# Kernel optimization log

Measured on AMD Instinct MI355X. Metric: run time of the kernel, lower is better.

Reference implementation:

```python
import math
import jax, jax.numpy as jnp
from jax import lax

D_MODEL = 1024
BATCH = 8
SEQ = 2048
DEPTH = 2

CTX_LEN = 256
GRID_W = 64
D_MIX = D_MODEL
NA_HEAD_DIM = 64
NA_WIDTH = 3 * D_MIX // 8
NA_HEADS = NA_WIDTH // NA_HEAD_DIM
WIN_ROWS = 8
WIN_COLS = 16
MLA_V_DIM = 64
MLA_WIDTH = 3 * D_MIX // 8
MLA_HEADS = MLA_WIDTH // MLA_V_DIM
MLA_NOPE = 64
MLA_ROPE = 32
MLA_QK = MLA_NOPE + MLA_ROPE
Q_LORA = 3 * D_MODEL // 8
KV_LORA = D_MODEL // 4
S5_WIDTH = D_MIX - NA_WIDTH - MLA_WIDTH
S5_GROUP = 16
S5_GROUPS = S5_WIDTH // S5_GROUP
S5_STATE = 64
DT_MIN = 0.001
DT_MAX = 0.1
D_FF = 2816
ROPE_THETA = 10000.0
EPS = 1e-6
Q_BLOCK = 128
N_MOD = 9
NEG_INF = -1e30
IN_SIZES = (NA_WIDTH, NA_WIDTH, NA_WIDTH, Q_LORA, KV_LORA, MLA_ROPE, S5_WIDTH)
IN_COLS = 3 * NA_WIDTH + Q_LORA + KV_LORA + MLA_ROPE + S5_WIDTH


def rms_norm(x, g):
    x32 = x.astype(jnp.float32)
    y = x32 * lax.rsqrt(jnp.mean(x32 * x32, axis=-1, keepdims=True) + EPS)
    return (y * g.astype(jnp.float32)).astype(x.dtype)


def modulate(x, g, shift, scale):
    return rms_norm(x, g) * (1 + scale) + shift


def swiglu(x, w_gu, w_down):
    gate, up = jnp.split(x @ w_gu, 2, axis=-1)
    return (jax.nn.silu(gate) * up) @ w_down


def split_cols(z):
    parts, off = [], 0
    for s in IN_SIZES:
        parts.append(z[..., off:off + s])
        off += s
    return parts


def attend(q, k, v, scale):
    s = jnp.einsum('bqhd,bkhd->bhqk', q, k).astype(jnp.float32) * scale
    p = jax.nn.softmax(s, axis=-1).astype(v.dtype)
    return jnp.einsum('bhqk,bkhd->bqhd', p, v)


def attend_joint(q, k1, v1, k2, v2, scale):
    s = jnp.concatenate([jnp.einsum('bqhd,bkhd->bhqk', q, k1),
                         jnp.einsum('bqhd,bkhd->bhqk', q, k2)], axis=-1).astype(jnp.float32) * scale
    p = jax.nn.softmax(s, axis=-1).astype(v1.dtype)
    n1 = k1.shape[1]
    return (jnp.einsum('bhqk,bkhd->bqhd', p[..., :n1], v1)
            + jnp.einsum('bhqk,bkhd->bqhd', p[..., n1:], v2))


def blocked_joint_attention(q, k, v, kc, vc, scale):
    B, N, H, d = q.shape
    nb = N // Q_BLOCK
    qb = q.reshape(B, nb, Q_BLOCK, H, d).transpose(1, 0, 2, 3, 4)
    ob = lax.map(lambda qi: attend_joint(qi, k, v, kc, vc, scale), qb)
    return ob.transpose(1, 0, 2, 3, 4).reshape(B, N, H * v.shape[-1])


def rope_2d(x, row, col):
    half = x.shape[-1] // 2
    quarter = half // 2
    inv = ROPE_THETA ** (-jnp.arange(quarter, dtype=jnp.float32) / quarter)

    def rot(y, pos):
        ang = pos[:, None] * inv
        cos = jnp.cos(ang)[:, None, :].astype(y.dtype)
        sin = jnp.sin(ang)[:, None, :].astype(y.dtype)
        y1, y2 = y[..., :quarter], y[..., quarter:]
        return jnp.concatenate([y1 * cos - y2 * sin, y2 * cos + y1 * sin], axis=-1)

    return jnp.concatenate([rot(x[..., :half], row), rot(x[..., half:], col)], axis=-1)


def rope_tail(x, row, col):
    return jnp.concatenate([x[..., :MLA_NOPE], rope_2d(x[..., MLA_NOPE:], row, col)], axis=-1)


def na_attention(q, k, v, kc, vc, rpb):
    B, N, H, hd = q.shape
    rows = N // GRID_W
    kh = min(WIN_ROWS, rows)
    r = jnp.arange(rows)
    row_start = jnp.clip(r - kh // 2, 0, rows - kh)
    key_rows = row_start[:, None] + jnp.arange(kh)[None, :]
    qg = q.reshape(B, rows, GRID_W, H, hd)
    kg = k.reshape(B, rows, GRID_W, H, hd)[:, key_rows].reshape(B, rows, kh * GRID_W, H, hd)
    vg = v.reshape(B, rows, GRID_W, H, hd)[:, key_rows].reshape(B, rows, kh * GRID_W, H, hd)
    cq = jnp.arange(GRID_W)
    col_start = jnp.clip(cq - WIN_COLS // 2, 0, GRID_W - WIN_COLS)
    kcol = jnp.tile(jnp.arange(GRID_W), kh)
    in_win = (kcol[None, :] >= col_start[:, None]) & (kcol[None, :] < col_start[:, None] + WIN_COLS)
    d_row = jnp.repeat(key_rows - r[:, None], GRID_W, axis=1)
    d_col = jnp.clip(kcol[None, :] - cq[:, None], -(WIN_COLS - 1), WIN_COLS - 1)
    bias = rpb[:, d_row[:, None, :] + WIN_ROWS - 1, d_col[None, :, :] + WIN_COLS - 1]
    scale = hd ** -0.5
    s_win = jnp.einsum('brqhd,brkhd->bhrqk', qg, kg).astype(jnp.float32) * scale + bias[None].astype(jnp.float32)
    s_win = jnp.where(in_win[None, None, None], s_win, NEG_INF)
    s_ctx = jnp.einsum('brqhd,bkhd->bhrqk', qg, kc).astype(jnp.float32) * scale
    p = jax.nn.softmax(jnp.concatenate([s_win, s_ctx], axis=-1), axis=-1).astype(v.dtype)
    kw = kh * GRID_W
    out = (jnp.einsum('bhrqk,brkhd->brqhd', p[..., :kw], vg)
           + jnp.einsum('bhrqk,bkhd->brqhd', p[..., kw:], vc))
    return out.reshape(B, N, H * hd)


def mla_queries(cq, g_cq, w_uq, g_q):
    B, N, _ = cq.shape
    q = (rms_norm(cq, g_cq) @ w_uq).reshape(B, N, MLA_HEADS, MLA_QK)
    return rms_norm(q, g_q)


def mla_keys_values(ckv, kr, g_ckv, w_ukv, g_k):
    B, N, _ = ckv.shape
    kv = (rms_norm(ckv, g_ckv) @ w_ukv).reshape(B, N, MLA_HEADS, MLA_NOPE + MLA_V_DIM)
    k_nope, v = kv[..., :MLA_NOPE], kv[..., MLA_NOPE:]
    k_rope = jnp.broadcast_to(kr[:, :, None, :], (B, N, MLA_HEADS, MLA_ROPE))
    k = rms_norm(jnp.concatenate([k_nope, k_rope], axis=-1), g_k)
    return k, v


def s5_discretize(lam_re, lam_im, log_dt, b_re, b_im):
    lam = lam_re.astype(jnp.float32) + 1j * lam_im.astype(jnp.float32)
    dt = jnp.exp(log_dt.astype(jnp.float32))[:, None]
    lam_bar = jnp.exp(lam * dt)
    b = b_re.astype(jnp.float32) + 1j * b_im.astype(jnp.float32)
    b_bar = ((lam_bar - 1) / lam)[..., None] * b
    return lam_bar, b_bar


def _scan_op(e1, e2):
    a1, b1 = e1
    a2, b2 = e2
    return a1 * a2, a2 * b1 + b2


def linear_scan(lam_bar, bu, h0, reverse):
    if h0 is not None:
        first = -1 if reverse else 0
        bu = bu.at[:, first].add(lam_bar * h0)
    a = jnp.broadcast_to(lam_bar, bu.shape)
    _, h = lax.associative_scan(_scan_op, (a, bu), axis=1, reverse=reverse)
    return h


def s5_mixer(ux, uc, need_ctx_out, lam_re, lam_im, log_dt, b_re, b_im, c_re, c_im, d_skip, w_glu, b_glu):
    B, N, _ = ux.shape
    L = uc.shape[1]
    uxg = ux.reshape(B, N, S5_GROUPS, S5_GROUP).astype(jnp.complex64)
    ucg = uc.reshape(B, L, S5_GROUPS, S5_GROUP).astype(jnp.complex64)
    ys_x, ys_c = [], []
    for d in range(2):
        reverse = d == 1
        lam_bar, b_bar = s5_discretize(lam_re[d], lam_im[d], log_dt[d], b_re[d], b_im[d])
        c_mat = c_re[d].astype(jnp.float32) + 1j * c_im[d].astype(jnp.float32)
        h_c = linear_scan(lam_bar, jnp.einsum('blgm,gpm->blgp', ucg, b_bar), None, reverse)
        h_last = h_c[:, 0] if reverse else h_c[:, -1]
        h_x = linear_scan(lam_bar, jnp.einsum('bngm,gpm->bngp', uxg, b_bar), h_last, reverse)
        ys_x.append(jnp.einsum('bngp,gmp->bngm', h_x, c_mat).real)
        if need_ctx_out:
            ys_c.append(jnp.einsum('blgp,gmp->blgm', h_c, c_mat).real)

    def readout(ys, u):
        y = (ys[0] + ys[1]).reshape(u.shape).astype(u.dtype) + d_skip * u
        a, g = jnp.split(jax.nn.gelu(y) @ w_glu + b_glu, 2, axis=-1)
        return a * jax.nn.sigmoid(g)

    ox = readout(ys_x, ux)
    oc = readout(ys_c, uc) if need_ctx_out else None
    return ox, oc


def token_mixers(zx, zc, need_ctx_out, row, col, na_qk_g, na_rpb, mla_cq_g, mla_ckv_g, mla_w_uq,
                 mla_w_ukv, mla_qk_g, s5_lam_re, s5_lam_im, s5_log_dt, s5_b_re, s5_b_im, s5_c_re,
                 s5_c_im, s5_d, s5_w_glu, s5_b_glu):
    B, N, _ = zx.shape
    L = zc.shape[1]
    qa_x, ka_x, va_x, cq_x, ckv_x, kr_x, u_x = split_cols(zx)
    qa_c, ka_c, va_c, cq_c, ckv_c, kr_c, u_c = split_cols(zc)

    def heads(t):
        return t.reshape(t.shape[0], t.shape[1], NA_HEADS, NA_HEAD_DIM)

    ka_ch = rms_norm(heads(ka_c), na_qk_g[1])
    va_ch = heads(va_c)
    a_x = na_attention(rms_norm(heads(qa_x), na_qk_g[0]), rms_norm(heads(ka_x), na_qk_g[1]),
                       heads(va_x), ka_ch, va_ch, na_rpb)
    kb_c, vb_c = mla_keys_values(ckv_c, kr_c, mla_ckv_g, mla_w_ukv, mla_qk_g[1])
    kb_x, vb_x = mla_keys_values(ckv_x, kr_x, mla_ckv_g, mla_w_ukv, mla_qk_g[1])
    qb_x = rope_tail(mla_queries(cq_x, mla_cq_g, mla_w_uq, mla_qk_g[0]), row, col)
    kb_x = rope_tail(kb_x, row, col)
    b_x = blocked_joint_attention(qb_x, kb_x, vb_x, kb_c, vb_c, MLA_QK ** -0.5)
    s_x, s_c = s5_mixer(u_x, u_c, need_ctx_out, s5_lam_re, s5_lam_im, s5_log_dt, s5_b_re, s5_b_im,
                        s5_c_re, s5_c_im, s5_d, s5_w_glu, s5_b_glu)
    ox = jnp.concatenate([a_x, b_x, s_x], axis=-1)
    if not need_ctx_out:
        return ox, None
    a_c = attend(rms_norm(heads(qa_c), na_qk_g[0]), ka_ch, va_ch, NA_HEAD_DIM ** -0.5).reshape(B, L, NA_WIDTH)
    qb_c = mla_queries(cq_c, mla_cq_g, mla_w_uq, mla_qk_g[0])
    b_c = attend(qb_c, kb_c, vb_c, MLA_QK ** -0.5).reshape(B, L, MLA_WIDTH)
    oc = jnp.concatenate([a_c, b_c, s_c], axis=-1)
    return ox, oc


def setup_inputs(seed: int = 0) -> dict:
    key = jax.random.key(seed)
    keys = jax.random.split(key, 32)
    ctr = [0]
    f32 = jnp.float32

    def nk():
        ctr[0] += 1
        return keys[ctr[0] - 1]

    def nrm(shape, std):
        return std * jax.random.normal(nk(), shape, f32)

    def gain(shape):
        return 1.0 + 0.02 * jax.random.normal(nk(), shape, f32)

    G, P, M = S5_GROUPS, S5_STATE, S5_GROUP
    lam_im_base = jnp.broadcast_to(math.pi * jnp.arange(P, dtype=f32), (DEPTH, 2, G, P))
    return {
        "x": nrm((BATCH, SEQ, D_MODEL), 1.0),
# ... rest of the reference not shown
```

## Files before the change

### kernel.hip

```cpp
#include <hip/hip_runtime.h>
#include <hip/hip_cooperative_groups.h>
#include <cstdio>
namespace cg = cooperative_groups;

#define LAS __attribute__((address_space(3)))
#define DI __device__ __forceinline__
typedef unsigned short bf16_t;
typedef short bf16x8 __attribute__((ext_vector_type(8)));
typedef short s16x4 __attribute__((ext_vector_type(4)));
typedef float f32x2 __attribute__((ext_vector_type(2)));
typedef float f32x4 __attribute__((ext_vector_type(4)));
typedef float f32x16 __attribute__((ext_vector_type(16)));
typedef unsigned u32x2 __attribute__((ext_vector_type(2)));
typedef unsigned u32x4 __attribute__((ext_vector_type(4)));
typedef __bf16 bf2_t __attribute__((ext_vector_type(2)));

constexpr int DM = 1024, NB = 8, SEQ = 2048, CTXL = 256;
constexpr int TX = NB * SEQ, TC = NB * CTXL, TT = TX + TC;
constexpr int DFF = 2816, NZ = 1792;
constexpr int ZQA = 0, ZKA = 384, ZCQ = 768, ZCKV = 1152, ZKR = 1408, ZU = 1440;
constexpr float EPSN = 1e-6f, LOG2E = 1.4426950408889634f;
constexpr int NCH = 36;

constexpr size_t SZ_WGU = (size_t)4 * 5632 * 1024 * 2, SZ_WDN = (size_t)4 * 1024 * 2816 * 2, SZ_WIN = (size_t)2 * NZ * 1024 * 2;
// ... 606 lines not shown
        float acc[8];
#pragma unroll
        for (int i = 0; i < 8; ++i) acc[i] = 0.f;
        for (int p = 0; p < 64; ++p) {
            const f32x2 c = cc[m * 64 + p], b = bb[p * 16 + mp];
            const float cbr = c.x * b.x - c.y * b.y, cbi = c.x * b.y + c.y * b.x;
#pragma unroll
            for (int i = 0; i < 8; ++i) { const f32x2 w = pw[(j0 + 2 * i) * 64 + p]; acc[i] += cbr * w.x - cbi * w.y; }
        }
#pragma unroll
        for (int i = 0; i < 8; ++i) T[((j0 + 2 * i) * 16 + m) * 16 + mp] = acc[i];
    }
    __syncthreads();
    bf16_t* Km = (bf16_t*)(ws + OFF_S5K) + (size_t)ldg * 65536;
    for (int ch = tid; ch < 8192; ch += 512) {
        const int row = ch >> 5, c0 = (ch & 31) * 8, t = row >> 4, m = row & 15, sx = c0 >> 4, mp0 = c0 & 15;
        const int lag = d == 0 ? t - sx : sx - t; float v[8];
#pragma unroll
        for (int i = 0; i < 8; ++i) v[i] = lag >= 0 ? T[(lag * 16 + m) * 16 + mp0 + i] : 0.f;
        *(u32x4*)(Km + (size_t)row * 256 + c0) = pack8(v);
    }
    bf16_t* Em = (bf16_t*)(ws + OFF_S5E) + (size_t)ldg * 32768;
    for (int ch = tid; ch < 4096; ch += 512) {
        const int row = ch >> 5, c0 = (ch & 31) * 8, p = row >> 1, c = row & 1, sx = c0 >> 4, mp0 = c0 & 15;
        const f32x2 w = pw[(d == 0 ? 15 - sx : sx) * 64 + p]; float v[8];
#pragma unroll
        for (int i = 0; i < 8; ++i) { const f32x2 b = bb[p * 16 + mp0 + i]; v[i] = c ? (w.x * b.y + w.y * b.x) : (w.x * b.x - w.y * b.y); }
        *(u32x4*)(Em + (size_t)row * 256 + c0) = pack8(v);
    }
    bf16_t* Fm = (bf16_t*)(ws + OFF_S5F) + (size_t)ldg * 32768;
    for (int ch = tid; ch < 4096; ch += 512) {
        const int row = ch >> 4, c0 = (ch & 15) * 8, t = row >> 4, m = row & 15, p0 = c0 >> 1; float v[8];
#pragma unroll
        for (int i = 0; i < 4; ++i) { const f32x2 w = pw[(d == 0 ? t + 1 : 16 - t) * 64 + p0 + i], c = cc[m * 64 + p0 + i];
            v[2 * i] = c.x * w.x - c.y * w.y; v[2 * i + 1] = -(c.x * w.y + c.y * w.x); }
        *(u32x4*)(Fm + (size_t)row * 128 + c0) = pack8(v);
    }
    __syncthreads();
}
DI void phase_s5_s1(const Params& P, int l) {
    const int tid_ = otid(); const int lane = tid_ & 63, fr = lane & 15, fq = lane >> 4, gw = (tid_ >> 6) * (int)gridDim.x + obid(), NGW = gridDim.x * 8;
    const bf16_t* z = (const bf16_t*)(ows(P) + OFF_Z);
    float* se = (float*)(ows(P) + OFF_SE);
    for (int it = gw; it < 2304; it += NGW) {
        const int cb = it % 72, gd = it / 72, d = gd & 1, g = gd >> 1, b = cb / 9, cc = 16 * (cb % 9) + fr;
        const bf16_t* Em = (const bf16_t*)(ows(P) + OFF_S5E) + (size_t)((l * 2 + d) * 16 + g) * 32768;
        bf16x8 uf[8];
#pragma unroll
        for (int ks = 0; ks < 8; ++ks) uf[ks] = *(const bf16x8*)(z + (size_t)s5_tok_row(b, cc, 2 * ks + (fq >> 1)) * NZ + ZU + 16 * g + 8 * (fq & 1));
        float* so = se + ((size_t)(((b * 16 + g) * 2 + d) * 144 + cc)) * 128 + 4 * fq;
#pragma unroll
        for (int rb = 0; rb < 8; ++rb) {
            bf16x8 a[8];
#pragma unroll
            for (int ks = 0; ks < 8; ++ks) a[ks] = *(const bf16x8*)(Em + (size_t)(rb * 16 + fr) * 256 + 32 * ks + 8 * fq);
            __builtin_amdgcn_sched_barrier(0);
            f32x4 acc = {0.f, 0.f, 0.f, 0.f};
#pragma unroll
            for (int ks = 0; ks < 8; ++ks) acc = __builtin_amdgcn_mfma_f32_16x16x32_bf16(a[ks], uf[ks], acc, 0, 0, 0);
            *(f32x4*)(so + 16 * rb) = acc;
            __builtin_amdgcn_sched_barrier(0);
        }
    }
}
DI void phase_s5_s2(const Params& P, int l, LAS unsigned char* lds) {
    const int tid_ = otid(); const int lane = tid_ & 63, wave = __builtin_amdgcn_readfirstlane(tid_ >> 6);
    const float* se = (const float*)(ows(P) + OFF_SE); bf16_t* hs = (bf16_t*)(ows(P) + OFF_SH);
    LAS f32x2* seg = (LAS f32x2*)lds;
    for (int line = obid(); line < 256; line += (int)gridDim.x) {
        const int d = line & 1, g = (line >> 1) & 15;
        const f32x2 lam = ((const f32x2*)(ows(P) + OFF_S5L16))[((l * 2 + d) * 16 + g) * 64 + lane];
        const float* sl = se + (size_t)line * 144 * 128 + 2 * lane; bf16_t* hl = hs + (size_t)line * 144 * 128 + 2 * lane;
        f32x2 ev[18];
#pragma unroll
        for (int i = 0; i < 18; ++i) { const int j = wave * 18 + i; const int cc = d == 0 ? j : (j < 16 ? 15 - j : 159 - j); ev[i] = *(const f32x2*)(sl + cc * 128); }
        float br = 0.f, bi = 0.f, ar = 1.f, ai = 0.f;
#pragma unroll
        for (int i = 0; i < 18; ++i) {
            const float nr = lam.x * br - lam.y * bi + ev[i].x, ni = lam.x * bi + lam.y * br + ev[i].y; br = nr; bi = ni;
            const float tr = lam.x * ar - lam.y * ai, ti = lam.x * ai + lam.y * ar; ar = tr; ai = ti;
        }
        seg[wave * 64 + lane] = (f32x2){br, bi};
        __syncthreads();
        float hr = 0.f, hi = 0.f;
        for (int sgi = 0; sgi < wave; ++sgi) { const f32x2 b2 = seg[sgi * 64 + lane]; const float nr = ar * hr - ai * hi + b2.x, ni = ar * hi + ai * hr + b2.y; hr = nr; hi = ni; }
#pragma unroll
        for (int i = 0; i < 18; ++i) {
            const int j = wave * 18 + i; const int cc = d == 0 ? j : (j < 16 ? 15 - j : 159 - j);
            *(unsigned*)(hl + cc * 128) = pk2(hr, hi);
            const float nr = lam.x * hr - lam.y * hi + ev[i].x, ni = lam.x * hi + lam.y * hr + ev[i].y; hr = nr; hi = ni;
        }
        __syncthreads();
    }
}
DI void phase_s5_s3(const Params& P, int l) {
    const int tid_ = otid(); const int lane = tid_ & 63, fr = lane & 15, fq = lane >> 4, gw = (tid_ >> 6) * (int)gridDim.x + obid(), NGW = gridDim.x * 8;
    const bf16_t* z = (const bf16_t*)(ows(P) + OFF_Z); const bf16_t* hs = (const bf16_t*)(ows(P) + OFF_SH); bf16_t* yb = (bf16_t*)(ows(P) + OFF_YB);
    for (int it = gw; it < 1152; it += NGW) {
        const int cbl = it % 9, b = (it / 9) & 7, g = it / 72;
        if (l == 1 && cbl == 0) continue;
        const int cc = 16 * cbl + fr;
        bf16x8 uf[8];
#pragma unroll
        for (int ks = 0; ks < 8; ++ks) uf[ks] = *(const bf16x8*)(z + (size_t)s5_tok_row(b, cc, 2 * ks + (fq >> 1)) * NZ + ZU + 16 * g + 8 * (fq & 1));
        f32x4 y[16];
#pragma unroll
        for (int t = 0; t < 16; ++t) y[t] = (f32x4){0.f, 0.f, 0.f, 0.f};
        const int ldg0 = (l * 2 + 0) * 16 + g;
        const bf16_t* Km0 = (const bf16_t*)(ows(P) + OFF_S5K) + (size_t)ldg0 * 65536 + (size_t)fr * 256 + 8 * fq;
        const bf16_t* Fm0 = (const bf16_t*)(ows(P) + OFF_S5F) + (size_t)ldg0 * 32768 + (size_t)fr * 128 + 8 * fq;
        const bf16_t* hp0 = hs + ((size_t)(((b * 16 + g) * 2 + 0) * 144 + cc)) * 128 + 8 * fq;
        bf16x8 hf[2][4];
#pragma unroll
        for (int d = 0; d < 2; ++d)
#pragma unroll
            for (int ks = 0; ks < 4; ++ks) hf[d][ks] = *(const bf16x8*)(hp0 + (size_t)d * 144 * 128 + 32 * ks);
#pragma unroll
        for (int t = 0; t < 16; ++t) {
            bf16x8 a[24]; int n = 0;
#pragma unroll
            for (int d = 0; d < 2; ++d) {
#pragma unroll
                for (int ks = 0; ks < 8; ++ks) if (d == 0 ? (2 * ks <= t) : (2 * ks + 1 >= t)) a[n++] = *(const bf16x8*)(Km0 + (size_t)d * 16 * 65536 + (size_t)t * 16 * 256 + 32 * ks);
#pragma unroll
                for (int ks = 0; ks < 4; ++ks) a[n++] = *(const bf16x8*)(Fm0 + (size_t)d * 16 * 32768 + (size_t)t * 16 * 128 + 32 * ks);
            }
            __builtin_amdgcn_sched_barrier(0);
            n = 0;
#pragma unroll
            for (int d = 0; d < 2; ++d) {
#pragma unroll
                for (int ks = 0; ks < 8; ++ks) if (d == 0 ? (2 * ks <= t) : (2 * ks + 1 >= t)) y[t] = __builtin_amdgcn_mfma_f32_16x16x32_bf16(a[n++], uf[ks], y[t], 0, 0, 0);
#pragma unroll
                for (int ks = 0; ks < 4; ++ks) y[t] = __builtin_amdgcn_mfma_f32_16x16x32_bf16(a[n++], hf[d][ks], y[t], 0, 0, 0);
            }
            __builtin_amdgcn_sched_barrier(0);
        }
        const f32x4 dv = *(const f32x4*)(P.in[oidx(25)] + l * 256 + 16 * g + 4 * fq);
#pragma unroll
        for (int t = 0; t < 16; ++t) {
            const size_t row = (size_t)s5_tok_row(b, cc, t);
            const u32x2 uw = *(const u32x2*)(z + row * NZ + ZU + 16 * g + 4 * fq);
            const f32x4 u = {bflo(uw.x), bfhi(uw.x), bflo(uw.y), bfhi(uw.y)};
            const f32x4 v = y[t] + dv * u;
            u32x2 w; w.x = pk2(gelu_tanh_f(v.x), gelu_tanh_f(v.y)); w.y = pk2(gelu_tanh_f(v.z), gelu_tanh_f(v.w));
            *(u32x2*)(yb + row * 256 + 16 * g + 4 * fq) = w;
        }
    }
}

template <int DQK, int MODE>
DI void attn_item(const Params& P, int l, int b, int h, int qb, LAS unsigned char* lds) {
    constexpr int KSTR = DQK * 2 + 16, NKS = DQK / 16, KCH = DQK / 8;
    constexpr int VS_OFF = 64 * 208, VSTR = 136, RPB_OFF = VS_OFF + 64 * 144;
    const int tid = otid(), wave = __builtin_amdgcn_readfirstlane(tid >> 6), lane = tid & 63, q = lane & 31, hh = lane >> 5;
    const bf16_t* Qg; const bf16_t* Kg; const bf16_t* Vt; int ldq, ldk, ocol;
    if (DQK == 96) { Qg = (const bf16_t*)(ows(P) + OFF_QM) + h * 96; ldq = 576; Kg = (const bf16_t*)(ows(P) + OFF_KM) + h * 96; ldk = 576; Vt = (const bf16_t*)(ows(P) + OFF_VTM) + (size_t)h * 64 * TT; ocol = 384 + h * 64; }
    else { Qg = (const bf16_t*)(ows(P) + OFF_Z) + ZQA + h * 64; ldq = NZ; Kg = (const bf16_t*)(ows(P) + OFF_Z) + ZKA + h * 64; ldk = NZ; Vt = (const bf16_t*)(ows(P) + OFF_VTA) + (size_t)h * 64 * TT; ocol = h * 64; }
    int qrow0, ntiles, rmin = 0, rq = 0, rs = 0;
    if (MODE == 0) { qrow0 = b * 2048 + 256 * qb + 32 * wave; ntiles = 36; }
    else if (MODE == 1) { rq = 4 * qb + (wave >> 1); qrow0 = b * 2048 + 64 * rq + 32 * (wave & 1);
        rmin = min(max(4 * qb - 4, 0), 24); const int rmax = min(max(4 * qb + 3 - 4, 0), 24) + 7; ntiles = 4 + (rmax - rmin + 1); rs = min(max(rq - 4, 0), 24); }
    else { qrow0 = TX + b * 256 + 32 * wave; ntiles = oidx(4); }
    if (MODE == 1) {
        const float* rp = P.in[oidx(12)] + (size_t)(l * 6 + h) * 465;
        for (int i = tid; i < 465; i += 512) ((LAS float*)(lds + RPB_OFF))[i] = rp[i] * LOG2E;
    }
    bf16x8 bq[NKS];
    { const bf16_t* qp = Qg + (size_t)(qrow0 + q) * ldq + 8 * hh;
#pragma unroll
      for (int ks = 0; ks < NKS; ++ks) bq[ks] = *(const bf16x8*)(qp + 16 * ks); }
    f32x16 O0, O1;
#pragma unroll
    for (int i = 0; i < 16; ++i) { O0[i] = 0.f; O1[i] = 0.f; }
    float lsum = 0.f;
    const int cq = 32 * (wave & 1) + q, cs = min(max(cq - 8, 0), 48);
    auto tile_row = [&](int i) -> int { if (i < 4) return TX + b * 256 + 64 * i; if (MODE == 1) return b * 2048 + 64 * (rmin + i - 4); return b * 2048 + 64 * (i - 4); };
    u32x4 pk0, pk1 = {0, 0, 0, 0}, pv;
    auto prefetch = [&](int i) {
        const int r0 = tile_row(i);
        { const int c = tid, row = c / KCH, cc = c % KCH; pk0 = *(const u32x4*)(Kg + (size_t)(r0 + row) * ldk + 8 * cc); }
        if (DQK == 96) { const int c = tid + 512; if (c < 64 * KCH) { const int row = c / KCH, cc = c % KCH; pk1 = *(const u32x4*)(Kg + (size_t)(r0 + row) * ldk + 8 * cc); } }
        { const int dv = tid >> 3, cc = tid & 7; pv = *(const u32x4*)(Vt + (size_t)dv * TT + r0 + 8 * cc); }
    };
    prefetch(0);
    for (int i = 0; i < ntiles; ++i) {
        __syncthreads();
        { const int c = tid, row = c / KCH, cc = c % KCH; *(LAS u32x4*)(lds + row * KSTR + 16 * cc) = pk0; }
        if (DQK == 96) { const int c = tid + 512; if (c < 64 * KCH) { const int row = c / KCH, cc = c % KCH; *(LAS u32x4*)(lds + row * KSTR + 16 * cc) = pk1; } }
        { const int dv = tid >> 3, cc = tid & 7; LAS u32x2* vp = (LAS u32x2*)(lds + VS_OFF + dv * VSTR + 16 * cc); vp[0] = (u32x2){pv.x, pv.y}; vp[1] = (u32x2){pv.z, pv.w}; }
        __syncthreads();
        if (i + 1 < ntiles) prefetch(i + 1);
        bool active = true; int kr = 0;
        if (MODE == 1 && i >= 4) { kr = rmin + i - 4; active = (kr >= rs) && (kr < rs + 8); }
        if (!active) continue;
        f32x16 s0, s1;
#pragma unroll
        for (int j = 0; j < 16; ++j) { s0[j] = 0.f; s1[j] = 0.f; }
        {
            constexpr int HK = 2;
#pragma unroll
            for (int hf = 0; hf < NKS / 2; ++hf) {
                bf16x8 ka0[HK], ka1[HK];
#pragma unroll
                for (int k2 = 0; k2 < HK; ++k2) { const int ks = hf * HK + k2; ka0[k2] = *(const LAS bf16x8*)(lds + q * KSTR + 32 * ks + 16 * hh); ka1[k2] = *(const LAS bf16x8*)(lds + (32 + q) * KSTR + 32 * ks + 16 * hh); }
                __builtin_amdgcn_sched_barrier(0);
#pragma unroll
                for (int k2 = 0; k2 < HK; ++k2) { const int ks = hf * HK + k2;
                    s0 = __builtin_amdgcn_mfma_f32_32x32x16_bf16(ka0[k2], bq[ks], s0, 0, 0, 0);
                    s1 = __builtin_amdgcn_mfma_f32_32x32x16_bf16(ka1[k2], bq[ks], s1, 0, 0, 0); }
                __builtin_amdgcn_sched_barrier(0);
            }
        }
        s16x4 vlo[2][2][2], vhi[2][2][2];
#pragma unroll
        for (int sp = 0; sp < 2; ++sp)
#pragma unroll
            for (int dvb = 0; dvb < 2; ++dvb) {
                const int off = VS_OFF + (32 * dvb + q) * VSTR + (16 * sp + 4 * hh) * 2;
                vlo[0][sp][dvb] = *(const LAS s16x4*)(lds + off); vhi[0][sp][dvb] = *(const LAS s16x4*)(lds + off + 16);
            }
        __builtin_amdgcn_sched_barrier(0);
        if (MODE == 1 && i >= 4) {
            const LAS float* rb = (const LAS float*)(lds + RPB_OFF) + (kr - rq + 7) * 31;
#pragma unroll
            for (int j = 0; j < 16; ++j) {
                const int kc0 = (j & 3) + 8 * (j >> 2) + 4 * hh, kc1 = kc0 + 32;
                const int i0 = min(max(kc0 - cq + 15, 0), 30), i1 = min(max(kc1 - cq + 15, 0), 30);
                const float b0 = rb[i0], b1 = rb[i1];
                s0[j] = (kc0 >= cs && kc0 < cs + 16) ? s0[j] + b0 : -1e30f;
                s1[j] = (kc1 >= cs && kc1 < cs + 16) ? s1[j] + b1 : -1e30f;
            }
        }
        float ps = 0.f;
#pragma unroll
        for (int j = 0; j < 16; ++j) { s0[j] = fast_exp2(s0[j]); s1[j] = fast_exp2(s1[j]); ps += s0[j] + s1[j]; }
        lsum += ps;
        bf16x8 bp[2][2];
#pragma unroll
        for (int sp = 0; sp < 2; ++sp) {
            u32x4 pw;
            pw.x = pk2(s0[8 * sp + 0], s0[8 * sp + 1]); pw.y = pk2(s0[8 * sp + 2], s0[8 * sp + 3]); pw.z = pk2(s0[8 * sp + 4], s0[8 * sp + 5]); pw.w = pk2(s0[8 * sp + 6], s0[8 * sp + 7]);
            bp[0][sp] = __builtin_bit_cast(bf16x8, pw);
            pw.x = pk2(s1[8 * sp + 0], s1[8 * sp + 1]); pw.y = pk2(s1[8 * sp + 2], s1[8 * sp + 3]); pw.z = pk2(s1[8 * sp + 4], s1[8 * sp + 5]); pw.w = pk2(s1[8 * sp + 6], s1[8 * sp + 7]);
            bp[1][sp] = __builtin_bit_cast(bf16x8, pw);
        }
        __builtin_amdgcn_sched_barrier(0);
#pragma unroll
        for (int sp = 0; sp < 2; ++sp)
#pragma unroll
            for (int dvb = 0; dvb < 2; ++dvb) {
                const int off = VS_OFF + (32 * dvb + q) * VSTR + (32 + 16 * sp + 4 * hh) * 2;
                vlo[1][sp][dvb] = *(const LAS s16x4*)(lds + off); vhi[1][sp][dvb] = *(const LAS s16x4*)(lds + off + 16);
            }
        __builtin_amdgcn_sched_barrier(0);
#pragma unroll
        for (int kb = 0; kb < 2; ++kb)
#pragma unroll
            for (int sp = 0; sp < 2; ++sp) {
                const bf16x8 av0 = __builtin_shufflevector(vlo[kb][sp][0], vhi[kb][sp][0], 0, 1, 2, 3, 4, 5, 6, 7), av1 = __builtin_shufflevector(vlo[kb][sp][1], vhi[kb][sp][1], 0, 1, 2, 3, 4, 5, 6, 7);
                O0 = __builtin_amdgcn_mfma_f32_32x32x16_bf16(av0, bp[kb][sp], O0, 0, 0, 0);
                O1 = __builtin_amdgcn_mfma_f32_32x32x16_bf16(av1, bp[kb][sp], O1, 0, 0, 0);
            }
    }
    lsum += shx(lsum, 32, lane);
    const float inv = 1.f / lsum;
    bf16_t* op = (bf16_t*)(ows(P) + OFF_OX) + (size_t)(qrow0 + q) * DM + ocol + 4 * hh;
#pragma unroll
    for (int g4 = 0; g4 < 4; ++g4) {
        u32x2 w0, w1;
        w0.x = pk2(O0[4 * g4] * inv, O0[4 * g4 + 1] * inv); w0.y = pk2(O0[4 * g4 + 2] * inv, O0[4 * g4 + 3] * inv);
        w1.x = pk2(O1[4 * g4] * inv, O1[4 * g4 + 1] * inv); w1.y = pk2(O1[4 * g4 + 2] * inv, O1[4 * g4 + 3] * inv);
        *(u32x2*)(op + 8 * g4) = w0; *(u32x2*)(op + 32 + 8 * g4) = w1;
    }
    __syncthreads();
}
DI void phase_attn(const Params& P, int l, LAS unsigned char* lds, volatile LAS unsigned* itw, int slot) {
    unsigned* ctr = (unsigned*)(ows(P) + OFF_CTR) + 16 * slot;
    const int nit = 384 + 384 + (l == 0 ? 96 : 0);
    for (;;) {
        __syncthreads();
        if (threadIdx.x == 0) *itw = atomicAdd(ctr, 1u);
        __syncthreads();
        const int it = (int)*itw;
        if (it >= nit) break;
        if (it < 384) { const int qb = it & 7, h = (it >> 3) % 6, b = it / 48; attn_item<96, 0>(P, l, b, h, qb, lds); }
        else if (it < 768) { const int j = it - 384; const int qb = j & 7, h = (j >> 3) % 6, b = j / 48; attn_item<64, 1>(P, l, b, h, qb, lds); }
        else { const int j = it - 768; const int hd = j % 12, b = j / 12; if (hd < 6) attn_item<64, 2>(P, l, b, hd, 0, lds); else attn_item<96, 2>(P, l, b, hd - 6, 0, lds); }
    }
}

__global__ void __launch_bounds__(512, 2) fwd_megakernel(Params P) {
    extern __shared__ __attribute__((aligned(16))) unsigned char smem[];
    __shared__ __attribute__((aligned(16))) unsigned sh_words[4];
    LAS unsigned char* lds = (LAS unsigned char*)smem;
    if (threadIdx.x < 4) sh_words[threadIdx.x] = 0u;
    __syncthreads();
    XcdBarrier xb = xcd_barrier_post((unsigned*)(ows(P) + OFF_BAR), (volatile LAS unsigned*)sh_words);
    volatile LAS unsigned* itw = (volatile LAS unsigned*)sh_words + 2;

    phase_prep(P, lds);
    if (P.ws == nullptr) cg::this_grid().sync();
    xcd_barrier(xb);

    for (int l = 0; l < 2; ++l) {
        const float* ml = (const float*)(ows(P) + OFF_MODS) + (size_t)l * 9 * 9216;
        const float* sx = l == 0 ? P.in[oidx(0)] : P.out; float* sc = ((float*)(ows(P) + OFF_HXC));
        const int M2 = l == 0 ? TT : TX;
        phase_modulate(sx, sc, TT, P.in[oidx(6)] + (l * 3 + 0) * 1024, ml + 0 * 1024, ml + 1 * 1024, ((bf16_t*)(ows(P) + OFF_A)), l == 1 ? (const float*)(ows(P) + OFF_OX) : (const float*)nullptr);
        xcd_barrier(xb);
        { pg8::EpiSwiglu e; e.H = ((bf16_t*)(ows(P) + OFF_H)); e.ldh = DFF; gemm_call(lds, ((bf16_t*)(ows(P) + OFF_A)), DM, (const bf16_t*)(ows(P) + OFF_WGU) + (size_t)(l * 2 + 0) * 5632 * 1024, 1024, TT, 5632, 1024, e, 0); }
        if (gridDim.x == 256) deferred_transposes(P, lds, l == 0 ? 0 : 99, 48);
        xcd_barrier(xb);
        { pg8::EpiResid e; e.rin_x = sx; e.rin_c = sc; e.rout_x = P.out; e.rout_c = ((float*)(ows(P) + OFF_HXC)); e.gate = ml + 2 * 1024; e.gs = 0.5f;
          gemm_call(lds, ((bf16_t*)(ows(P) + OFF_H)), DFF, (const bf16_t*)(ows(P) + OFF_WDN) + (size_t)(l * 2 + 0) * 1024 * 2816, 2816, TX, 1024, 2816, e, 0); }
        for (int kq = 0; kq < 4; ++kq) {
          const int koff = kq < 2 ? 768 * kq : 1536 + 640 * (kq - 2), klen = kq < 2 ? 768 : 640;
          pg8::EpiResidAtomicC e; e.rout_c = ((float*)(ows(P) + OFF_OX)) + (size_t)kq * TC * DM; e.gate = ml + 2 * 1024; e.gs = 0.5f;
          gemm_call(lds, ((bf16_t*)(ows(P) + OFF_H)) + (size_t)TX * DFF + koff, DFF, (const bf16_t*)(ows(P) + OFF_WDN) + (size_t)(l * 2 + 0) * 1024 * 2816 + koff, 2816, TC, 1024, klen, e, 256 - 32 * kq); }
        if (gridDim.x == 256) deferred_transposes(P, lds, l == 0 ? 1 : 99, 128);
        xcd_barrier(xb);
        phase_modulate(P.out, ((float*)(ows(P) + OFF_HXC)), TT, P.in[oidx(6)] + (l * 3 + 1) * 1024, ml + 3 * 1024, ml + 4 * 1024, ((bf16_t*)(ows(P) + OFF_A)), (const float*)(ows(P) + OFF_OX));
        xcd_barrier(xb);
        { pg8::EpiStore e; e.O = ((bf16_t*)(ows(P) + OFF_Z)); e.ldo = NZ; e.rows_valid = TT; e.cols_valid = NZ; e.kmap = 0;
          gemm_call(lds, ((bf16_t*)(ows(P) + OFF_A)), DM, (const bf16_t*)(ows(P) + OFF_WIN) + (size_t)l * NZ * 1024, 1024, TT, NZ, 1024, e, 0); }
        xcd_barrier(xb);
        phase_znorm(P, l);
        phase_s5_s1(P, l);
        xcd_barrier(xb);
        phase_s5_s2(P, l, lds);
        { pg8::EpiStore e; e.O = (bf16_t*)(ows(P) + OFF_QM); e.ldo = 576; e.rows_valid = TT; e.cols_valid = 576; e.kmap = 0;
          gemm_call(lds, ((bf16_t*)(ows(P) + OFF_Z)) + ZCQ, NZ, (const bf16_t*)(ows(P) + OFF_WUQ) + (size_t)l * 768 * 384, 384, l == 0 ? TT : TX, 768, 384, e, 0); }
        { pg8::EpiStore e; e.O = (bf16_t*)(ows(P) + OFF_KM); e.ldo = 576; e.rows_valid = TT; e.cols_valid = 384; e.kmap = 1;
          gemm_call(lds, ((bf16_t*)(ows(P) + OFF_Z)) + ZCKV, NZ, (const bf16_t*)(ows(P) + OFF_WUK) + (size_t)l * 512 * 256, 256, TT, 512, 256, e, 40); }
        { pg8::EpiStore e; e.O = (bf16_t*)(ows(P) + OFF_VTM); e.ldo = TT; e.rows_valid = 384; e.cols_valid = TT; e.kmap = 0;
          gemm_call(lds, (const bf16_t*)(ows(P) + OFF_WUV) + (size_t)l * 512 * 256, 256, ((bf16_t*)(ows(P) + OFF_Z)) + ZCKV, NZ, 512, TT, 256, e, 152); }
        { pg8::EpiStore e; e.O = (bf16_t*)(ows(P) + OFF_VTA); e.ldo = TT; e.rows_valid = 384; e.cols_valid = TT; e.kmap = 0;
          gemm_call(lds, (const bf16_t*)(ows(P) + OFF_WVA) + (size_t)l * 512 * 1024, 1024, ((bf16_t*)(ows(P) + OFF_A)), DM, 512, TT, 1024, e, 8); }
        xcd_barrier(xb);
        phase_finish(P, l);
        phase_s5_s3(P, l);
        xcd_barrier(xb);
        { pg8::EpiGlu e; e.O = ((bf16_t*)(ows(P) + OFF_OX)); e.ldo = DM; e.col_base = 768; e.bias = P.in[oidx(27)] + l * 512;
          gemm_call(lds, (const bf16_t*)(ows(P) + OFF_YB), 256, (const bf16_t*)(ows(P) + OFF_WGLU) + (size_t)l * 512 * 256, 256, M2, 512, 256, e, 0); }
        phase_attn(P, l, lds, itw, l * 2 + 1);
        xcd_barrier(xb);
        { pg8::EpiResid e; e.rin_x = P.out; e.rin_c = ((float*)(ows(P) + OFF_HXC)); e.rout_x = P.out; e.rout_c = ((float*)(ows(P) + OFF_HXC)); e.gate = ml + 5 * 1024; e.gs = 1.0f;
          gemm_call(lds, ((bf16_t*)(ows(P) + OFF_OX)), DM, (const bf16_t*)(ows(P) + OFF_WOUT) + (size_t)l * 1024 * 1024, 1024, TX, 1024, 1024, e, 0); }
        if (l == 0) for (int kq = 0; kq < 4; ++kq) {
          pg8::EpiResidAtomicC e; e.rout_c = ((float*)(ows(P) + OFF_Z)) + (size_t)kq * TC * DM; e.gate = ml + 5 * 1024; e.gs = 1.0f;
          gemm_call(lds, ((bf16_t*)(ows(P) + OFF_OX)) + (size_t)TX * DM + kq * 256, DM, (const bf16_t*)(ows(P) + OFF_WOUT) + (size_t)l * 1024 * 1024 + kq * 256, 1024, TC, 1024, 256, e, 256 - 32 * kq); }
        xcd_barrier(xb);
        phase_modulate(P.out, ((float*)(ows(P) + OFF_HXC)), M2, P.in[oidx(6)] + (l * 3 + 2) * 1024, ml + 6 * 1024, ml + 7 * 1024, ((bf16_t*)(ows(P) + OFF_A)), l == 0 ? (const float*)(ows(P) + OFF_Z) : (const float*)nullptr);
        xcd_barrier(xb);
        { pg8::EpiSwiglu e; e.H = ((bf16_t*)(ows(P) + OFF_H)); e.ldh = DFF; gemm_call(lds, ((bf16_t*)(ows(P) + OFF_A)), DM, (const bf16_t*)(ows(P) + OFF_WGU) + (size_t)(l * 2 + 1) * 5632 * 1024, 1024, M2, 5632, 1024, e, 0); }
        if (gridDim.x == 256) deferred_transposes(P, lds, l == 0 ? 2 : 99, 48);
        xcd_barrier(xb);
        { pg8::EpiResid e; e.rin_x = P.out; e.rin_c = ((float*)(ows(P) + OFF_HXC)); e.rout_x = P.out; e.rout_c = ((float*)(ows(P) + OFF_HXC)); e.gate = ml + 8 * 1024; e.gs = 0.5f;
          gemm_call(lds, ((bf16_t*)(ows(P) + OFF_H)), DFF, (const bf16_t*)(ows(P) + OFF_WDN) + (size_t)(l * 2 + 1) * 1024 * 2816, 2816, TX, 1024, 2816, e, 0); }
        if (l == 0) for (int kq = 0; kq < 4; ++kq) {
          const int koff = kq < 2 ? 768 * kq : 1536 + 640 * (kq - 2), klen = kq < 2 ? 768 : 640;
          pg8::EpiResidAtomicC e; e.rout_c = ((float*)(ows(P) + OFF_OX)) + (size_t)kq * TC * DM; e.gate = ml + 8 * 1024; e.gs = 0.5f;
          gemm_call(lds, ((bf16_t*)(ows(P) + OFF_H)) + (size_t)TX * DFF + koff, DFF, (const bf16_t*)(ows(P) + OFF_WDN) + (size_t)(l * 2 + 1) * 1024 * 2816 + koff, 2816, TC, 1024, klen, e, 256 - 32 * kq); }
        if (gridDim.x == 256) deferred_transposes(P, lds, l == 0 ? 3 : 99, 128);
        if (l == 0) xcd_barrier(xb);
    }
}

constexpr int LDS_BYTES = 131072;
extern "C" void kernel_launch(void* const* d_in, const int* in_sizes, int n_in, void* d_out, int out_size, void* d_ws, size_t ws_size, hipStream_t stream) {
    static int grid = 0;
    if (grid == 0) {
        if (n_in != 28 || ws_size < WS_END) { fprintf(stderr, "kernel_launch: unexpected inputs (n_in %d, ws %zu < %zu)\n", n_in, ws_size, (size_t)WS_END); grid = -1; return; }
        int dev = 0, cus = 0, per_cu = 0;
        hipGetDevice(&dev); hipDeviceGetAttribute(&cus, hipDeviceAttributeMultiprocessorCount, dev);
        if (hipFuncSetAttribute((const void*)fwd_megakernel, hipFuncAttributeMaxDynamicSharedMemorySize, LDS_BYTES) != hipSuccess) { fprintf(stderr, "kernel_launch: hipFuncSetAttribute failed\n"); grid = -1; return; }
        hipOccupancyMaxActiveBlocksPerMultiprocessor(&per_cu, (const void*)fwd_megakernel, 512, LDS_BYTES);
        if (per_cu < 1) { fprintf(stderr, "kernel_launch: occupancy query says %d\n", per_cu); per_cu = 1; }
        (void)hipGetLastError();
        grid = cus;
    }
    if (grid < 0) return;
    hipMemsetAsync((char*)d_ws + OFF_BAR, 0, 20480, stream);
    Params p{};
    for (int i = 0; i < 28; ++i) p.in[i] = (const float*)d_in[i];
    p.out = (float*)d_out; p.ws = (unsigned char*)d_ws;
    void* args[] = {&p};
    hipError_t e = hipLaunchCooperativeKernel((const void*)fwd_megakernel, dim3(grid), dim3(512), args, LDS_BYTES, stream);
    if (e != hipSuccess) fprintf(stderr, "cooperative launch failed: %s (grid %d)\n", hipGetErrorString(e), grid);
}
```

Before: 2.601 ms.

## Double-buffer attention K/V tiles and interleave softmax exp with MFMA across tile pairs

```diff
diff --git a/kernel.hip b/kernel.hip
--- a/kernel.hip
+++ b/kernel.hip
@@ -782,7 +782,7 @@
 template <int DQK, int MODE>
 DI void attn_item(const Params& P, int l, int b, int h, int qb, LAS unsigned char* lds) {
     constexpr int KSTR = DQK * 2 + 16, NKS = DQK / 16, KCH = DQK / 8;
-    constexpr int VS_OFF = 64 * 208, VSTR = 136, RPB_OFF = VS_OFF + 64 * 144;
+    constexpr int KBUF = 64 * 208, VS_OFF = 2 * KBUF, VSTR = 136, VBUF = 64 * 136, RPB_OFF = VS_OFF + 2 * VBUF;
     const int tid = otid(), wave = __builtin_amdgcn_readfirstlane(tid >> 6), lane = tid & 63, q = lane & 31, hh = lane >> 5;
     const bf16_t* Qg; const bf16_t* Kg; const bf16_t* Vt; int ldq, ldk, ocol;
     if (DQK == 96) { Qg = (const bf16_t*)(ows(P) + OFF_QM) + h * 96; ldq = 576; Kg = (const bf16_t*)(ows(P) + OFF_KM) + h * 96; ldk = 576; Vt = (const bf16_t*)(ows(P) + OFF_VTM) + (size_t)h * 64 * TT; ocol = 384 + h * 64; }
@@ -806,24 +806,24 @@
     float lsum = 0.f;
     const int cq = 32 * (wave & 1) + q, cs = min(max(cq - 8, 0), 48);
     auto tile_row = [&](int i) -> int { if (i < 4) return TX + b * 256 + 64 * i; if (MODE == 1) return b * 2048 + 64 * (rmin + i - 4); return b * 2048 + 64 * (i - 4); };
-    u32x4 pk0, pk1 = {0, 0, 0, 0}, pv;
-    auto prefetch = [&](int i) {
+    u32x4 pkA0, pkA1 = {0, 0, 0, 0}, pvA, pkB0, pkB1 = {0, 0, 0, 0}, pvB;
+    auto prefetch = [&](int i, u32x4& pk0, u32x4& pk1, u32x4& pv) {
         const int r0 = tile_row(i);
         { const int c = tid, row = c / KCH, cc = c % KCH; pk0 = *(const u32x4*)(Kg + (size_t)(r0 + row) * ldk + 8 * cc); }
         if (DQK == 96) { const int c = tid + 512; if (c < 64 * KCH) { const int row = c / KCH, cc = c % KCH; pk1 = *(const u32x4*)(Kg + (size_t)(r0 + row) * ldk + 8 * cc); } }
         { const int dv = tid >> 3, cc = tid & 7; pv = *(const u32x4*)(Vt + (size_t)dv * TT + r0 + 8 * cc); }
     };
-    prefetch(0);
-    for (int i = 0; i < ntiles; ++i) {
-        __syncthreads();
-        { const int c = tid, row = c / KCH, cc = c % KCH; *(LAS u32x4*)(lds + row * KSTR + 16 * cc) = pk0; }
-        if (DQK == 96) { const int c = tid + 512; if (c < 64 * KCH) { const int row = c / KCH, cc = c % KCH; *(LAS u32x4*)(lds + row * KSTR + 16 * cc) = pk1; } }
-        { const int dv = tid >> 3, cc = tid & 7; LAS u32x2* vp = (LAS u32x2*)(lds + VS_OFF + dv * VSTR + 16 * cc); vp[0] = (u32x2){pv.x, pv.y}; vp[1] = (u32x2){pv.z, pv.w}; }
-        __syncthreads();
-        if (i + 1 < ntiles) prefetch(i + 1);
+    auto stage = [&](int buf, const u32x4& pk0, const u32x4& pk1, const u32x4& pv) {
+        LAS unsigned char* kb_ = lds + buf * KBUF; LAS unsigned char* vb_ = lds + VS_OFF + buf * VBUF;
+        { const int c = tid, row = c / KCH, cc = c % KCH; *(LAS u32x4*)(kb_ + row * KSTR + 16 * cc) = pk0; }
+        if (DQK == 96) { const int c = tid + 512; if (c < 64 * KCH) { const int row = c / KCH, cc = c % KCH; *(LAS u32x4*)(kb_ + row * KSTR + 16 * cc) = pk1; } }
+        { const int dv = tid >> 3, cc = tid & 7; LAS u32x2* vp = (LAS u32x2*)(vb_ + dv * VSTR + 16 * cc); vp[0] = (u32x2){pv.x, pv.y}; vp[1] = (u32x2){pv.z, pv.w}; }
+    };
+    auto compute = [&](int i, int buf) {
+        const LAS unsigned char* kl = lds + buf * KBUF; const LAS unsigned char* vl = lds + VS_OFF + buf * VBUF;
         bool active = true; int kr = 0;
         if (MODE == 1 && i >= 4) { kr = rmin + i - 4; active = (kr >= rs) && (kr < rs + 8); }
-        if (!active) continue;
+        if (!active) return;
         f32x16 s0, s1;
 #pragma unroll
         for (int j = 0; j < 16; ++j) { s0[j] = 0.f; s1[j] = 0.f; }
@@ -833,7 +833,7 @@
             for (int hf = 0; hf < NKS / 2; ++hf) {
                 bf16x8 ka0[HK], ka1[HK];
 #pragma unroll
-                for (int k2 = 0; k2 < HK; ++k2) { const int ks = hf * HK + k2; ka0[k2] = *(const LAS bf16x8*)(lds + q * KSTR + 32 * ks + 16 * hh); ka1[k2] = *(const LAS bf16x8*)(lds + (32 + q) * KSTR + 32 * ks + 16 * hh); }
+                for (int k2 = 0; k2 < HK; ++k2) { const int ks = hf * HK + k2; ka0[k2] = *(const LAS bf16x8*)(kl + q * KSTR + 32 * ks + 16 * hh); ka1[k2] = *(const LAS bf16x8*)(kl + (32 + q) * KSTR + 32 * ks + 16 * hh); }
                 __builtin_amdgcn_sched_barrier(0);
 #pragma unroll
                 for (int k2 = 0; k2 < HK; ++k2) { const int ks = hf * HK + k2;
@@ -847,8 +847,8 @@
         for (int sp = 0; sp < 2; ++sp)
 #pragma unroll
             for (int dvb = 0; dvb < 2; ++dvb) {
-                const int off = VS_OFF + (32 * dvb + q) * VSTR + (16 * sp + 4 * hh) * 2;
-                vlo[0][sp][dvb] = *(const LAS s16x4*)(lds + off); vhi[0][sp][dvb] = *(const LAS s16x4*)(lds + off + 16);
+                const int off = (32 * dvb + q) * VSTR + (16 * sp + 4 * hh) * 2;
+                vlo[0][sp][dvb] = *(const LAS s16x4*)(vl + off); vhi[0][sp][dvb] = *(const LAS s16x4*)(vl + off + 16);
             }
         __builtin_amdgcn_sched_barrier(0);
         if (MODE == 1 && i >= 4) {
@@ -880,8 +880,8 @@
         for (int sp = 0; sp < 2; ++sp)
 #pragma unroll
             for (int dvb = 0; dvb < 2; ++dvb) {
-                const int off = VS_OFF + (32 * dvb + q) * VSTR + (32 + 16 * sp + 4 * hh) * 2;
-                vlo[1][sp][dvb] = *(const LAS s16x4*)(lds + off); vhi[1][sp][dvb] = *(const LAS s16x4*)(lds + off + 16);
+                const int off = (32 * dvb + q) * VSTR + (32 + 16 * sp + 4 * hh) * 2;
+                vlo[1][sp][dvb] = *(const LAS s16x4*)(vl + off); vhi[1][sp][dvb] = *(const LAS s16x4*)(vl + off + 16);
             }
         __builtin_amdgcn_sched_barrier(0);
 #pragma unroll
@@ -892,6 +892,90 @@
                 O0 = __builtin_amdgcn_mfma_f32_32x32x16_bf16(av0, bp[kb][sp], O0, 0, 0, 0);
                 O1 = __builtin_amdgcn_mfma_f32_32x32x16_bf16(av1, bp[kb][sp], O1, 0, 0, 0);
             }
+    };
+    auto compute_pair = [&]() {
+        const LAS unsigned char* kA = lds + q * KSTR + 16 * hh; const LAS unsigned char* kB = kA + KBUF;
+        const LAS unsigned char* vA = lds + VS_OFF + q * VSTR + 8 * hh; const LAS unsigned char* vB = vA + VBUF;
+        f32x16 a0, a1, b0, b1;
+#pragma unroll
+        for (int j = 0; j < 16; ++j) { a0[j] = 0.f; a1[j] = 0.f; b0[j] = 0.f; b1[j] = 0.f; }
+#pragma unroll
+        for (int hf = 0; hf < NKS / 2; ++hf) {
+            bf16x8 ka0[2], ka1[2];
+#pragma unroll
+            for (int k2 = 0; k2 < 2; ++k2) { const int ks = hf * 2 + k2; ka0[k2] = *(const LAS bf16x8*)(kA + 32 * ks); ka1[k2] = *(const LAS bf16x8*)(kA + 32 * KSTR + 32 * ks); }
+            __builtin_amdgcn_sched_barrier(0);
+#pragma unroll
+            for (int k2 = 0; k2 < 2; ++k2) { const int ks = hf * 2 + k2;
+                a0 = __builtin_amdgcn_mfma_f32_32x32x16_bf16(ka0[k2], bq[ks], a0, 0, 0, 0);
+                a1 = __builtin_amdgcn_mfma_f32_32x32x16_bf16(ka1[k2], bq[ks], a1, 0, 0, 0); }
+            __builtin_amdgcn_sched_barrier(0);
+        }
+        float psA = 0.f;
+        { bf16x8 kf0 = *(const LAS bf16x8*)(kB), kf1 = *(const LAS bf16x8*)(kB + 32 * KSTR);
+#pragma unroll
+          for (int ks = 0; ks < NKS; ++ks) {
+              const bf16x8 c0 = kf0, c1 = kf1;
+              if (ks + 1 < NKS) { kf0 = *(const LAS bf16x8*)(kB + 32 * (ks + 1)); kf1 = *(const LAS bf16x8*)(kB + 32 * KSTR + 32 * (ks + 1)); }
+              b0 = __builtin_amdgcn_mfma_f32_32x32x16_bf16(c0, bq[ks], b0, 0, 0, 0);
+              b1 = __builtin_amdgcn_mfma_f32_32x32x16_bf16(c1, bq[ks], b1, 0, 0, 0);
+#pragma unroll
+              for (int t = (ks * 32) / NKS; t < ((ks + 1) * 32) / NKS; ++t) { if (t < 16) { a0[t] = fast_exp2(a0[t]); psA += a0[t]; } else { a1[t - 16] = fast_exp2(a1[t - 16]); psA += a1[t - 16]; } }
+              __builtin_amdgcn_sched_barrier(0);
+          } }
+        lsum += psA;
+        bf16x8 bp[2][2];
+#pragma unroll
+        for (int sp = 0; sp < 2; ++sp) {
+            u32x4 pw;
+            pw.x = pk2(a0[8 * sp + 0], a0[8 * sp + 1]); pw.y = pk2(a0[8 * sp + 2], a0[8 * sp + 3]); pw.z = pk2(a0[8 * sp + 4], a0[8 * sp + 5]); pw.w = pk2(a0[8 * sp + 6], a0[8 * sp + 7]);
+            bp[0][sp] = __builtin_bit_cast(bf16x8, pw);
+            pw.x = pk2(a1[8 * sp + 0], a1[8 * sp + 1]); pw.y = pk2(a1[8 * sp + 2], a1[8 * sp + 3]); pw.z = pk2(a1[8 * sp + 4], a1[8 * sp + 5]); pw.w = pk2(a1[8 * sp + 6], a1[8 * sp + 7]);
+            bp[1][sp] = __builtin_bit_cast(bf16x8, pw);
+        }
+        float psB = 0.f;
+        { s16x4 l0 = *(const LAS s16x4*)(vA), h0 = *(const LAS s16x4*)(vA + 16), l1 = *(const LAS s16x4*)(vA + 32 * VSTR), h1 = *(const LAS s16x4*)(vA + 32 * VSTR + 16);
+#pragma unroll
+          for (int mi = 0; mi < 4; ++mi) {
+              const bf16x8 av0 = __builtin_shufflevector(l0, h0, 0, 1, 2, 3, 4, 5, 6, 7), av1 = __builtin_shufflevector(l1, h1, 0, 1, 2, 3, 4, 5, 6, 7);
+              if (mi + 1 < 4) { const int off = 32 * (mi + 1); l0 = *(const LAS s16x4*)(vA + off); h0 = *(const LAS s16x4*)(vA + off + 16); l1 = *(const LAS s16x4*)(vA + 32 * VSTR + off); h1 = *(const LAS s16x4*)(vA + 32 * VSTR + off + 16); }
+              O0 = __builtin_amdgcn_mfma_f32_32x32x16_bf16(av0, bp[mi >> 1][mi & 1], O0, 0, 0, 0);
+              O1 = __builtin_amdgcn_mfma_f32_32x32x16_bf16(av1, bp[mi >> 1][mi & 1], O1, 0, 0, 0);
+#pragma unroll
+              for (int t = 8 * mi; t < 8 * mi + 8; ++t) { if (t < 16) { b0[t] = fast_exp2(b0[t]); psB += b0[t]; } else { b1[t - 16] = fast_exp2(b1[t - 16]); psB += b1[t - 16]; } }
+              __builtin_amdgcn_sched_barrier(0);
+          } }
+        lsum += psB;
+#pragma unroll
+        for (int sp = 0; sp < 2; ++sp) {
+            u32x4 pw;
+            pw.x = pk2(b0[8 * sp + 0], b0[8 * sp + 1]); pw.y = pk2(b0[8 * sp + 2], b0[8 * sp + 3]); pw.z = pk2(b0[8 * sp + 4], b0[8 * sp + 5]); pw.w = pk2(b0[8 * sp + 6], b0[8 * sp + 7]);
+            bp[0][sp] = __builtin_bit_cast(bf16x8, pw);
+            pw.x = pk2(b1[8 * sp + 0], b1[8 * sp + 1]); pw.y = pk2(b1[8 * sp + 2], b1[8 * sp + 3]); pw.z = pk2(b1[8 * sp + 4], b1[8 * sp + 5]); pw.w = pk2(b1[8 * sp + 6], b1[8 * sp + 7]);
+            bp[1][sp] = __builtin_bit_cast(bf16x8, pw);
+        }
+        { s16x4 l0 = *(const LAS s16x4*)(vB), h0 = *(const LAS s16x4*)(vB + 16), l1 = *(const LAS s16x4*)(vB + 32 * VSTR), h1 = *(const LAS s16x4*)(vB + 32 * VSTR + 16);
+#pragma unroll
+          for (int mi = 0; mi < 4; ++mi) {
+              const bf16x8 av0 = __builtin_shufflevector(l0, h0, 0, 1, 2, 3, 4, 5, 6, 7), av1 = __builtin_shufflevector(l1, h1, 0, 1, 2, 3, 4, 5, 6, 7);
+              if (mi + 1 < 4) { const int off = 32 * (mi + 1); l0 = *(const LAS s16x4*)(vB + off); h0 = *(const LAS s16x4*)(vB + off + 16); l1 = *(const LAS s16x4*)(vB + 32 * VSTR + off); h1 = *(const LAS s16x4*)(vB + 32 * VSTR + off + 16); }
+              O0 = __builtin_amdgcn_mfma_f32_32x32x16_bf16(av0, bp[mi >> 1][mi & 1], O0, 0, 0, 0);
+              O1 = __builtin_amdgcn_mfma_f32_32x32x16_bf16(av1, bp[mi >> 1][mi & 1], O1, 0, 0, 0);
+              __builtin_amdgcn_sched_barrier(0);
+          } }
+    };
+    prefetch(0, pkA0, pkA1, pvA);
+    if (ntiles > 1) prefetch(1, pkB0, pkB1, pvB);
+    for (int i = 0; i < ntiles; i += 2) {
+        const bool two = i + 1 < ntiles;
+        __syncthreads();
+        stage(0, pkA0, pkA1, pvA);
+        if (two) stage(1, pkB0, pkB1, pvB);
+        __syncthreads();
+        if (i + 2 < ntiles) prefetch(i + 2, pkA0, pkA1, pvA);
+        if (i + 3 < ntiles) prefetch(i + 3, pkB0, pkB1, pvB);
+        if (MODE != 1 && two) compute_pair();
+        else { compute(i, 0); if (two) compute(i + 1, 1); }
     }
     lsum += shx(lsum, 32, lane);
     const float inv = 1.f / lsum;
```

Result: no change. 2.591 ms (-0.4%).
